# Optimization experiments

Hardware: AMD Instinct MI355X
Metric: run time of the kernel (lower is better)

Reference implementation:

```python
"""Hybrid decoder trunk: DEPTH interleaved layers over a shared residual stream.

Layer i uses token mixer (i mod 2): even layers use a causal multi-scale pooling
mixer (PoolFormer style), odd layers use MoBA block-sparse attention with partial
rotary. Every layer then cross-attends (4 heads) into fixed memory tokens and
applies a squared-ReLU MLP. Every sub-layer is sandwich-normalised:
x <- x + RMSNorm_post(f(RMSNorm_pre(x))).

Inputs:  x (BATCH, SEQ, D_MODEL), mem (BATCH, 256, D_MODEL), per-layer weights.
Output:  (BATCH, SEQ, D_MODEL).
"""
import jax, jax.numpy as jnp
from jax import lax

D_MODEL = 1024
BATCH = 8
SEQ = 2048
DEPTH = 4

N_MEM = 256
N_MIXERS = 2
N_POOL_LAYERS = (DEPTH + 1) // 2
N_MOBA_LAYERS = DEPTH // 2
POOL_GROUPS = 4
POOL_WINDOWS = (2, 4, 8, 16)
POOL_GW = D_MODEL // POOL_GROUPS
MOBA_HEADS = 8
HEAD_DIM = D_MODEL // MOBA_HEADS
ROT_DIM = HEAD_DIM // 4
ROPE_THETA = 500000.0
MOBA_BLOCK = 256
MOBA_TOPK = 3
Q_CHUNK = 16
MEM_HEADS = 4
MEM_HEAD_DIM = D_MODEL // MEM_HEADS
D_FF = 4 * D_MODEL
RMS_EPS = 1e-6
N_NORMS = 6


def rms_norm(x, g):
    xf = x.astype(jnp.float32)
    y = xf * lax.rsqrt(jnp.mean(xf * xf, axis=-1, keepdims=True) + RMS_EPS)
    return (y * g.astype(jnp.float32)).astype(x.dtype)


def apply_partial_rope(x, cos, sin):
    half = ROT_DIM // 2
    xr = x[..., :ROT_DIM].astype(jnp.float32)
    x1, x2 = xr[..., :half], xr[..., half:]
    rot = jnp.concatenate([x1 * cos - x2 * sin, x2 * cos + x1 * sin], axis=-1)
    return jnp.concatenate([rot.astype(x.dtype), x[..., ROT_DIM:]], axis=-1)


def pool_mixer(h, w_in, w_group, scale):
    b, s, _ = h.shape
    u = (h @ w_in).reshape(b, s, POOL_GROUPS, POOL_GW)
    uf = u.astype(jnp.float32)
    cs = jnp.concatenate([jnp.zeros((b, 1, POOL_GROUPS, POOL_GW), jnp.float32),
                          jnp.cumsum(uf, axis=1)], axis=1)
    t = jnp.arange(s)
    outs = []
    for g, w in enumerate(POOL_WINDOWS):
        csg = cs[:, :, g]
        cs_lo = jnp.concatenate([jnp.zeros((b, w - 1, POOL_GW), jnp.float32), csg],
                                axis=1)[:, :s]
        win_sum = csg[:, 1:] - cs_lo
        cnt = jnp.minimum(t + 1, w).astype(jnp.float32)[None, :, None]
        outs.append(win_sum / cnt - uf[:, :, g])
    pooled = jnp.stack(outs, axis=2).astype(h.dtype)
    y = jnp.einsum('bsgc,gcd->bsgd', pooled, w_group).reshape(b, s, D_MODEL)
    return y * scale


def moba_attention(h, w_qkv, w_o, cos, sin):
    b, s, _ = h.shape
    qkv = (h @ w_qkv).reshape(b, s, 3, MOBA_HEADS, HEAD_DIM)
    q = jnp.transpose(qkv[:, :, 0], (0, 2, 1, 3))
    k = jnp.transpose(qkv[:, :, 1], (0, 2, 1, 3))
    v = jnp.transpose(qkv[:, :, 2], (0, 2, 1, 3))
    q = apply_partial_rope(q, cos, sin) * (HEAD_DIM ** -0.5)
    k = apply_partial_rope(k, cos, sin)
    n_blk = -(-s // MOBA_BLOCK)
    pad = n_blk * MOBA_BLOCK - s
    kb = jnp.pad(k, ((0, 0), (0, 0), (0, pad), (0, 0))).reshape(
        b, MOBA_HEADS, n_blk, MOBA_BLOCK, HEAD_DIM)
    vb = jnp.pad(v, ((0, 0), (0, 0), (0, pad), (0, 0))).reshape(
        b, MOBA_HEADS, n_blk, MOBA_BLOCK, HEAD_DIM)
    k_mean = jnp.mean(kb.astype(jnp.float32), axis=3)
    k_sel = min(MOBA_TOPK, n_blk)
    bi = jnp.arange(b)[:, None, None, None]
    hi = jnp.arange(MOBA_HEADS)[None, :, None, None]
    blk_ids = jnp.arange(n_blk)
    key_off = jnp.arange(MOBA_BLOCK)

    def chunk(c):
        start = c * Q_CHUNK
        qc = lax.dynamic_slice_in_dim(q, start, Q_CHUNK, axis=2)
        qpos = start + jnp.arange(Q_CHUNK)
        qblk = start // MOBA_BLOCK
        gate = jnp.einsum('bhqd,bhnd->bhqn', qc.astype(jnp.float32), k_mean)
        gate = jnp.where(blk_ids < qblk, gate, -jnp.inf)
        _, sel = lax.top_k(gate, k_sel)
        valid = sel < qblk
        ks = kb[bi, hi, sel]
        vs = vb[bi, hi, sel]
        s_sel = jnp.einsum('bhqd,bhqrkd->bhqrk', qc, ks).astype(jnp.float32)
        s_sel = jnp.where(valid[..., None], s_sel, -jnp.inf).reshape(
            b, MOBA_HEADS, Q_CHUNK, k_sel * MOBA_BLOCK)
        k_own = lax.dynamic_index_in_dim(kb, qblk, axis=2, keepdims=False)
        v_own = lax.dynamic_index_in_dim(vb, qblk, axis=2, keepdims=False)
        s_own = jnp.einsum('bhqd,bhkd->bhqk', qc, k_own).astype(jnp.float32)
        own_pos = qblk * MOBA_BLOCK + key_off
        s_own = jnp.where(own_pos[None, :] <= qpos[:, None], s_own, -jnp.inf)
        p = jax.nn.softmax(jnp.concatenate([s_sel, s_own], axis=-1), axis=-1).astype(v.dtype)
        p_sel = p[..., :k_sel * MOBA_BLOCK].reshape(b, MOBA_HEADS, Q_CHUNK, k_sel, MOBA_BLOCK)
        p_own = p[..., k_sel * MOBA_BLOCK:]
        return (jnp.einsum('bhqrk,bhqrkd->bhqd', p_sel, vs)
                + jnp.einsum('bhqk,bhkd->bhqd', p_own, v_own))

    o = lax.map(chunk, jnp.arange(s // Q_CHUNK))
    o = jnp.transpose(o, (1, 0, 3, 2, 4)).reshape(b, s, D_MODEL)
    return o @ w_o


def memory_cross_attention(h, mem_n, w_q, w_kv, w_o):
    b, s, _ = h.shape
    m = mem_n.shape[1]
    q = (h @ w_q).reshape(b, s, MEM_HEADS, MEM_HEAD_DIM)
    kv = (mem_n @ w_kv).reshape(b, m, 2, MEM_HEADS, MEM_HEAD_DIM)
    k, v = kv[:, :, 0], kv[:, :, 1]
    sc = jnp.einsum('bshd,bmhd->bhsm', q, k).astype(jnp.float32) * (MEM_HEAD_DIM ** -0.5)
    p = jax.nn.softmax(sc, axis=-1).astype(v.dtype)
    o = jnp.einsum('bhsm,bmhd->bshd', p, v).reshape(b, s, D_MODEL)
    return o @ w_o


def sq_relu_mlp(h, w1, w2):
    a = jax.nn.relu(h @ w1)
    return (a * a) @ w2


def setup_inputs(seed: int = 0) -> dict:
    key = jax.random.key(seed)
    ks = jax.random.split(key, 16)
    f32 = jnp.float32

    def w(k, shape, fan_in):
        return jax.random.normal(k, shape, f32) * (fan_in ** -0.5)

    return {
        "x": jax.random.normal(ks[0], (BATCH, SEQ, D_MODEL), f32),
        "mem": jax.random.normal(ks[1], (BATCH, N_MEM, D_MODEL), f32),
        "norm_gains": 1.0 + 0.02 * jax.random.normal(ks[2], (DEPTH, N_NORMS, D_MODEL), f32),
        "mem_norm": 1.0 + 0.02 * jax.random.normal(ks[3], (DEPTH, D_MODEL), f32),
        "pool_w_in": w(ks[4], (N_POOL_LAYERS, D_MODEL, D_MODEL), D_MODEL),
        "pool_w_group": w(ks[5], (N_POOL_LAYERS, POOL_GROUPS, POOL_GW, POOL_GW), POOL_GW),
        "pool_scale": 1.0 + 0.1 * jax.random.normal(ks[6], (N_POOL_LAYERS, D_MODEL), f32),
        "moba_w_qkv": w(ks[7], (N_MOBA_LAYERS, D_MODEL, 3 * D_MODEL), D_MODEL),
        "moba_w_o": w(ks[8], (N_MOBA_LAYERS, D_MODEL, D_MODEL), D_MODEL),
        "xa_w_q": w(ks[9], (DEPTH, D_MODEL, D_MODEL), D_MODEL),
        "xa_w_kv": w(ks[10], (DEPTH, D_MODEL, 2 * D_MODEL), D_MODEL),
        "xa_w_o": w(ks[11], (DEPTH, D_MODEL, D_MODEL), D_MODEL),
        "mlp_w1": w(ks[12], (DEPTH, D_MODEL, D_FF), D_MODEL),
        "mlp_w2": w(ks[13], (DEPTH, D_FF, D_MODEL), D_FF),
    }


def reference(x, mem, norm_gains, mem_norm, pool_w_in, pool_w_group, pool_scale,
              moba_w_qkv, moba_w_o, xa_w_q, xa_w_kv, xa_w_o, mlp_w1, mlp_w2):
    s = x.shape[1]
    pos = jnp.arange(s, dtype=jnp.float32)
    inv_freq = ROPE_THETA ** (-jnp.arange(0, ROT_DIM, 2, dtype=jnp.float32) / ROT_DIM)
    ang = pos[:, None] * inv_freq[None, :]
    cos, sin = jnp.cos(ang), jnp.sin(ang)
    for i in range(DEPTH):
        j = i // N_MIXERS
        hn = rms_norm(x, norm_gains[i, 0])
        if i % N_MIXERS == 0:
            y = pool_mixer(hn, pool_w_in[j], pool_w_group[j], pool_scale[j])
        else:
            y = moba_attention(hn, moba_w_qkv[j], moba_w_o[j], cos, sin)
        x = x + rms_norm(y, norm_gains[i, 1])
        mem_n = rms_norm(mem, mem_norm[i])
        y = memory_cross_attention(rms_norm(x, norm_gains[i, 2]), mem_n,
                                   xa_w_q[i], xa_w_kv[i], xa_w_o[i])
        x = x + rms_norm(y, norm_gains[i, 3])
        y = sq_relu_mlp(rms_norm(x, norm_gains[i, 4]), mlp_w1[i], mlp_w2[i])
        x = x + rms_norm(y, norm_gains[i, 5])
    return x
```

## Files before the change

### kernel.hip

```cpp
#include <hip/hip_runtime.h>
#include <hip/hip_cooperative_groups.h>
#include <cstdio>
#include <cstdint>
namespace cg = cooperative_groups;

#ifndef PROBE
#define PROBE 0
#endif
#ifndef MULTI_LAUNCH
#define MULTI_LAUNCH 0
#endif

#define LAS __attribute__((address_space(3)))
typedef _Float16 f16;
typedef _Float16 h8 __attribute__((ext_vector_type(8)));
typedef _Float16 h4 __attribute__((ext_vector_type(4)));
typedef _Float16 h2 __attribute__((ext_vector_type(2)));
typedef short s16x4 __attribute__((ext_vector_type(4)));
typedef float f32x2 __attribute__((ext_vector_type(2)));
typedef float f32x4 __attribute__((ext_vector_type(4)));
typedef float f32x16 __attribute__((ext_vector_type(16)));
typedef unsigned u32x4 __attribute__((ext_vector_type(4)));
typedef unsigned u32x2 __attribute__((ext_vector_type(2)));

// ... 85 lines not shown
    const float qs = (which == 0) ? g.cscale : 1.f;
    float ksum[2][8];
#pragma unroll
    for (int bj = 0; bj < 2; ++bj)
#pragma unroll
      for (int e = 0; e < 8; ++e) ksum[bj][e] = 0.f;
#pragma unroll
    for (int ai = 0; ai < 2; ++ai)
#pragma unroll
      for (int m = 0; m < 4; ++m) {
        const int row = row0 + ai * HALF + m * 16;
        f16* rowp = g.O + (size_t)row * g.ldc + col0;
        float cv[8], sv[8];
        if (dorope) {
          const float* rp = g.rope + (size_t)(row & (SEQ - 1)) * 16 + 8 * (fq & 1);
          const f32x4 c0 = *(const f32x4*)rp, c1 = *(const f32x4*)(rp + 4), s0 = *(const f32x4*)(rp + SEQ * 16), s1 = *(const f32x4*)(rp + SEQ * 16 + 4);
          const float sg = (fq < 2) ? -1.f : 1.f;
#pragma unroll
          for (int e = 0; e < 4; ++e) { cv[e] = c0[e]; cv[4 + e] = c1[e]; sv[e] = s0[e] * sg; sv[4 + e] = s1[e] * sg; }
        }
#pragma unroll
        for (int bj = 0; bj < 2; ++bj) {
          float v[8];
#pragma unroll
          for (int e = 0; e < 4; ++e) { v[e] = acc[ai][bj][m][0][e]; v[4 + e] = acc[ai][bj][m][1][e]; }
          if (dorope) {
#pragma unroll
            for (int e = 0; e < 8; ++e) { const float p = __shfl_xor(v[e], 32); v[e] = v[e] * cv[e] + p * sv[e]; }
          }
          if (which == 1) {
#pragma unroll
            for (int e = 0; e < 8; ++e) ksum[bj][e] += v[e];
          }
          u32x4 w;
          w.x = pk_f16(v[0] * qs, v[1] * qs); w.y = pk_f16(v[2] * qs, v[3] * qs); w.z = pk_f16(v[4] * qs, v[5] * qs); w.w = pk_f16(v[6] * qs, v[7] * qs);
          *(u32x4*)(rowp + bj * HALF) = w;
        }
      }
    if (which == 1 && g.kmean) {
      const int b = u.pm >> 3, blk = u.pm & 7;
#pragma unroll
      for (int bj = 0; bj < 2; ++bj) {
        const int head = 2 * (u.pn & 3) + bj;
        float* kp = g.kmean + ((size_t)((b * 8 + head) * 8 + blk)) * 128 + wc * 32 + 8 * fq;
#pragma unroll
        for (int e = 0; e < 8; ++e) {
          float s = ksum[bj][e];
          s += __shfl_xor(s, 1); s += __shfl_xor(s, 2); s += __shfl_xor(s, 4); s += __shfl_xor(s, 8);
          if (fr == 0) atomicAdd(kp + e, s);
        }
      }
    }
  }
}

__device__ __forceinline__ void gemm_phase(LAS unsigned char* lds, const GemmDesc& g, int G, int c, const int tid) {
  const int wid = __builtin_amdgcn_readfirstlane(tid >> 6), lane = tid & 63, wr = wid >> 2, wc = wid & 3, fr = lane & 15, fq = lane >> 4;
  const int K = g.K, nt = K / BK;
  unsigned voffA[2], voffB[2];
#pragma unroll
  for (int i = 0; i < 2; ++i) { int R, C; stage_rc(tid * 16 + i * 8192, R, C); const int Rb = (R & ~31) + perm32(R & 31);
    voffA[i] = (unsigned)(R * g.lda + C) * 2u; voffB[i] = (unsigned)(Rb * g.ldb + C) * 2u; }
  const size_t kstep = (size_t)(BK * 2);
  const size_t hstepA = (size_t)HALF * g.lda * 2, hstepB = (size_t)HALF * g.ldb * 2;
  const size_t tstepA = 2 * hstepA, tstepB = 2 * hstepB;
  const unsigned ldsw = (unsigned)wid * 1024u;
  const int aoff = lds_byte(wr * 64 + fr, fq * 8), boff = lds_byte(wc * 32 + fr, fq * 8);
#define UA(u) ((size_t)(u).pm * tstepA + (g.mode == GM_GROUPED ? (size_t)(u).pn * 512 : 0))
#define UB(u) ((size_t)(g.mode == GM_KVM ? (((u).pm >> 3) * 8 + (u).pn) : (u).pn) * tstepB)
#define PG8_SA(b, h) (((b) * 2 + (h)) * HTB)
#define PG8_SB(b, h) ((4 + (b) * 2 + (h)) * HTB)
#define PG8_STAGE(bufoff, gbase, voff) do { _Pragma("unroll") for (int _i = 0; _i < 2; ++_i) \
    __builtin_amdgcn_global_load_lds((const unsigned*)((const char*)(gbase) + (voff)[_i]), (LAS unsigned*)(lds + (bufoff) + ldsw + _i * 8192), 16, 0, 0); } while (0)
#define PG8_LDA(dst, b, h) do { _Pragma("unroll") for (int m = 0; m < 4; ++m) _Pragma("unroll") for (int k = 0; k < 2; ++k) dst[m][k] = *(const LAS h8*)(lds + PG8_SA(b, h) + aoff + m * 2048 + k * 1024); } while (0)
#define PG8_LDB(dst, b, h) do { _Pragma("unroll") for (int n = 0; n < 2; ++n) _Pragma("unroll") for (int k = 0; k < 2; ++k) dst[n][k] = *(const LAS h8*)(lds + PG8_SB(b, h) + boff + n * 2048 + k * 1024); } while (0)
#define PG8_MMA(ai, bj, At, Bt) do { __builtin_amdgcn_s_setprio(1); _Pragma("unroll") for (int m = 0; m < 4; ++m) _Pragma("unroll") for (int n = 0; n < 2; ++n) _Pragma("unroll") for (int k = 0; k < 2; ++k) \
    acc[ai][bj][m][n] = __builtin_amdgcn_mfma_f32_16x16x32_f16(Bt[n][k], At[m][k], acc[ai][bj][m][n], 0, 0, 0); __builtin_amdgcn_s_setprio(0); } while (0)
#define PG8_WAIT_V(n) asm volatile("s_waitcnt vmcnt(" #n ")" ::: "memory")
#define PG8_WAIT_L(n) asm volatile("s_waitcnt lgkmcnt(" #n ")" ::: "memory")
#define PG8_BAR __builtin_amdgcn_s_barrier()
#define PG8_SCHED __builtin_amdgcn_sched_barrier(0)
  Unit cur, nxt; int ui = 0;
  if (!sched_next(g, G, c, 0, cur)) return;
  f32x4 acc[2][2][4][2];
#pragma unroll
  for (int a = 0; a < 2; ++a)
#pragma unroll
    for (int b = 0; b < 2; ++b)
#pragma unroll
      for (int m = 0; m < 4; ++m)
#pragma unroll
        for (int n = 0; n < 2; ++n) acc[a][b][m][n] = (f32x4){0.f, 0.f, 0.f, 0.f};
  h8 At[4][2], B0[2][2], B1[2][2];
  const char* cA = (const char*)g.A + UA(cur); const char* cB = (const char*)g.Bt + UB(cur);
  PG8_STAGE(PG8_SB(0, 0), cB, voffB); PG8_STAGE(PG8_SB(0, 1), cB + hstepB, voffB); PG8_STAGE(PG8_SA(0, 0), cA, voffA); PG8_STAGE(PG8_SA(0, 1), cA + hstepA, voffA);
  if (wr == 1) PG8_BAR;
  PG8_WAIT_V(2); PG8_BAR;
  PG8_STAGE(PG8_SB(1, 0), cB + kstep, voffB); PG8_STAGE(PG8_SA(1, 0), cA + kstep, voffA); PG8_STAGE(PG8_SB(1, 1), cB + hstepB + kstep, voffB);
  PG8_WAIT_V(6); PG8_BAR;
  for (;;) {
    const bool has_next = sched_next(g, G, c, ui + 1, nxt);
    const char* nA = has_next ? (const char*)g.A + UA(nxt) : cA; const char* nB = has_next ? (const char*)g.Bt + UB(nxt) : cB;
    for (int t = 0; t < nt; t += 2) {
      const bool last = (t == nt - 2);
      const char* a1 = cA + (size_t)(t + 1) * kstep;
      const char* a2 = last ? nA : cA + (size_t)(t + 2) * kstep; const char* b2 = last ? nB : cB + (size_t)(t + 2) * kstep;
      const char* a3 = a2 + kstep; const char* b3 = b2 + kstep;
      PG8_LDB(B0, 0, 0); PG8_LDB(B1, 0, 1); PG8_SCHED; PG8_LDA(At, 0, 0); PG8_STAGE(PG8_SA(1, 1), a1 + hstepA, voffA);
      PG8_WAIT_V(8); PG8_WAIT_L(0); PG8_BAR; PG8_MMA(0, 0, At, B0); PG8_MMA(0, 1, At, B1); PG8_BAR; PG8_SCHED;
      PG8_LDA(At, 0, 1); PG8_STAGE(PG8_SB(0, 0), b2, voffB); PG8_STAGE(PG8_SB(0, 1), b2 + hstepB, voffB); PG8_STAGE(PG8_SA(0, 0), a2, voffA);
      PG8_WAIT_V(8); PG8_WAIT_L(0); PG8_BAR; PG8_MMA(1, 0, At, B0); PG8_MMA(1, 1, At, B1); PG8_BAR; PG8_SCHED;
      PG8_LDB(B0, 1, 0); PG8_LDB(B1, 1, 1); PG8_SCHED; PG8_LDA(At, 1, 0); PG8_STAGE(PG8_SA(0, 1), a2 + hstepA, voffA);
      PG8_WAIT_V(8); PG8_WAIT_L(0); PG8_BAR; PG8_MMA(0, 0, At, B0); PG8_MMA(0, 1, At, B1); PG8_BAR; PG8_SCHED;
      PG8_LDA(At, 1, 1); PG8_STAGE(PG8_SB(1, 0), b3, voffB); PG8_STAGE(PG8_SB(1, 1), b3 + hstepB, voffB); PG8_STAGE(PG8_SA(1, 0), a3, voffA);
      PG8_WAIT_V(8); PG8_WAIT_L(0); PG8_BAR; PG8_MMA(1, 0, At, B0); PG8_MMA(1, 1, At, B1); PG8_BAR; PG8_SCHED;
    }
    if (wr == 0) PG8_BAR;
    gemm_epilogue(acc, g, cur, wr, wc, fr, fq);
    if (!has_next) break;
#pragma unroll
    for (int a = 0; a < 2; ++a)
#pragma unroll
      for (int b = 0; b < 2; ++b)
#pragma unroll
        for (int m = 0; m < 4; ++m)
#pragma unroll
          for (int n = 0; n < 2; ++n) acc[a][b][m][n] = (f32x4){0.f, 0.f, 0.f, 0.f};
    cur = nxt; cA = nA; cB = nB; ++ui;
    if (wr == 1) PG8_BAR;
  }
  PG8_WAIT_V(0);
  PG8_BAR;
#undef UA
#undef UB
#undef PG8_SA
#undef PG8_SB
#undef PG8_STAGE
#undef PG8_LDA
#undef PG8_LDB
#undef PG8_MMA
#undef PG8_WAIT_V
#undef PG8_WAIT_L
#undef PG8_BAR
#undef PG8_SCHED
}

__device__ __forceinline__ s16x4 vtr(const LAS unsigned char* p) { return __builtin_amdgcn_ds_read_tr16_b64_v4i16((LAS s16x4*)p); }

template <int HD, bool MOBA>
__device__ __forceinline__ void attn_unit(LAS unsigned char* lds, const f16* Qg, int ldq, const f16* Kg, const f16* Vg, int ldkv,
                                          f16* Og, int ldo, int qb, const float* kmg, const int tid) {
  constexpr int KS = HD * 2 + 16, VS = 320, KT_BYTES = 64 * KS, VT_BYTES = 64 * VS;
  constexpr int NSTEP = HD / 16, NPASS = HD / 128, KCH = HD / 8, KPT = 64 * KCH / 512, VPT = 2;
  LAS unsigned char* Kl = lds; LAS unsigned char* Vl = lds + KT_BYTES; LAS float* kml = (LAS float*)(lds + KT_BYTES + VT_BYTES);
  const int lane = tid & 63, wid = __builtin_amdgcn_readfirstlane(tid >> 6), r32 = lane & 31, hi = lane >> 5;
  const float NEG = -INFINITY;
  constexpr bool QREG = (HD == 128);
  constexpr int NQF = QREG ? NSTEP : 1;
  h8 qf[NQF];
  const f16* qrow = Qg + (size_t)(wid * 32 + r32) * ldq + hi * 8;
  if (QREG) {
#pragma unroll
    for (int s = 0; s < NQF; ++s) qf[s] = *(const h8*)(qrow + s * 16); }
  unsigned selmask = 0;
  if (MOBA) {
    for (int idx = tid; idx < qb * 128; idx += 512) kml[idx] = kmg[idx];
    __syncthreads();
    float gate[7];
#pragma unroll
    for (int j = 0; j < 7; ++j) {
      gate[j] = NEG;
      if (j < qb) {
        float a = 0.f;
#pragma unroll
        for (int s = 0; s < NSTEP; ++s) {
          const f32x4 k0 = *(const LAS f32x4*)(kml + j * 128 + s * 16 + hi * 8), k1 = *(const LAS f32x4*)(kml + j * 128 + s * 16 + hi * 8 + 4);
          a += (float)qf[s][0] * k0[0] + (float)qf[s][1] * k0[1] + (float)qf[s][2] * k0[2] + (float)qf[s][3] * k0[3]
             + (float)qf[s][4] * k1[0] + (float)qf[s][5] * k1[1] + (float)qf[s][6] * k1[2] + (float)qf[s][7] * k1[3];
        }
        a += __shfl_xor(a, 32);
        gate[j] = a;
      }
    }
    if (qb <= 3) selmask = (1u << qb) - 1u;
    else {
#pragma unroll
      for (int rnd = 0; rnd < 3; ++rnd) {
        float best = NEG; int bi = 0;
#pragma unroll
        for (int j = 0; j < 7; ++j) { const bool ok = (j < qb) && !((selmask >> j) & 1u) && (gate[j] > best); if (ok) { best = gate[j]; bi = j; } }
        selmask |= 1u << bi;
      }
    }
  }
  const int NT = MOBA ? 4 * (qb + 1) : 4;
  const LAS unsigned char* kb = Kl + r32 * KS + hi * 16;
  const LAS unsigned char* vb = Vl + (((lane & 15) >> 2) + 4 * hi) * VS + (16 * ((lane >> 4) & 1) + 4 * (lane & 3)) * 2;
#pragma unroll 1
  for (int pass = 0; pass < NPASS; ++pass) {
    f32x16 o[4];
#pragma unroll
    for (int d = 0; d < 4; ++d)
#pragma unroll
      for (int r = 0; r < 16; ++r) o[d][r] = 0.f;
    float m_run = NEG, l_run = 0.f;
    u32x4 kreg[KPT], vreg[VPT];
#define ATT_KEY0(t) (MOBA ? (((t) < 4 ? qb : (((t) - 4) >> 2)) * 256 + ((t) & 3) * 64) : (t) * 64)
#define ATT_LOAD(t) do { const int key0_ = ATT_KEY0(t); \
      _Pragma("unroll") for (int i = 0; i < KPT; ++i) { const int id = tid + 512 * i, row = id / KCH, ch = id % KCH; kreg[i] = *(const u32x4*)(Kg + (size_t)(key0_ + row) * ldkv + ch * 8); } \
      _Pragma("unroll") for (int i = 0; i < VPT; ++i) { const int id = tid + 512 * i, row = id >> 4, ch = id & 15; vreg[i] = *(const u32x4*)(Vg + pass * 128 + (size_t)(key0_ + row) * ldkv + ch * 8); } } while (0)
    ATT_LOAD(0);
#pragma unroll 1
    for (int t = 0; t < NT; ++t) {
#pragma unroll
      for (int i = 0; i < KPT; ++i) { const int id = tid + 512 * i, row = id / KCH, ch = id % KCH; *(LAS u32x4*)(Kl + row * KS + ch * 16) = kreg[i]; }
#pragma unroll
      for (int i = 0; i < VPT; ++i) { const int id = tid + 512 * i, row = id >> 4, ch = id & 15; *(LAS u32x4*)(Vl + row * VS + ch * 16) = vreg[i]; }
      __syncthreads();
      if (t + 1 < NT) ATT_LOAD(t + 1);
      const int blk = MOBA ? (t < 4 ? qb : ((t - 4) >> 2)) : 0, kt = t & 3;
      const bool own = MOBA && (t < 4);
      bool need = true;
      if (MOBA) { if (own) need = (kt <= (wid >> 1)); else need = (__ballot((selmask >> blk) & 1u) != 0ull); }
      if (need) {
        f32x16 p0, p1;
#pragma unroll
        for (int r = 0; r < 16; ++r) { p0[r] = 0.f; p1[r] = 0.f; }
        const f16* qr = qrow; if (!QREG) asm volatile("" : "+v"(qr));
#pragma unroll
        for (int s = 0; s < NSTEP; ++s) {
          const h8 k0 = *(const LAS h8*)(kb + s * 32), k1 = *(const LAS h8*)(kb + 32 * KS + s * 32);
          const h8 q = QREG ? qf[QREG ? s : 0] : *(const h8*)(qr + s * 16);
          p0 = __builtin_amdgcn_mfma_f32_32x32x16_f16(k0, q, p0, 0, 0, 0);
          p1 = __builtin_amdgcn_mfma_f32_32x32x16_f16(k1, q, p1, 0, 0, 0);
        }
        if (MOBA) {
          if (own) {
            const int qpos = wid * 32 + r32, kbase = kt * 64 + 4 * hi;
#pragma unroll
            for (int r = 0; r < 16; ++r) { const int kv = kbase + (r & 3) + 8 * (r >> 2); if (kv > qpos) p0[r] = NEG; if (kv + 32 > qpos) p1[r] = NEG; }
          } else if (!((selmask >> blk) & 1u)) {
#pragma unroll
            for (int r = 0; r < 16; ++r) { p0[r] = NEG; p1[r] = NEG; }
          }
        }
        float mx = fmaxf(p0[0], p1[0]);
#pragma unroll
        for (int r = 1; r < 16; ++r) mx = fmaxf(mx, fmaxf(p0[r], p1[r]));
        mx = fmaxf(mx, __shfl_xor(mx, 32));
        const float m_new = fmaxf(m_run, mx);
        const float alpha = __builtin_amdgcn_exp2f(m_run - m_new);
        m_run = m_new;
        float ps = 0.f;
#pragma unroll
        for (int r = 0; r < 16; ++r) { p0[r] = __builtin_amdgcn_exp2f(p0[r] - m_new); p1[r] = __builtin_amdgcn_exp2f(p1[r] - m_new); ps += p0[r] + p1[r]; }
        l_run = l_run * alpha + ps;
#pragma unroll
        for (int d = 0; d < 4; ++d)
#pragma unroll
          for (int r = 0; r < 16; ++r) o[d][r] *= alpha;
        h8 pf[4];
        { u32x4 w;
          w.x = pk_f16(p0[0], p0[1]); w.y = pk_f16(p0[2], p0[3]); w.z = pk_f16(p0[4], p0[5]); w.w = pk_f16(p0[6], p0[7]); pf[0] = __builtin_bit_cast(h8, w);
          w.x = pk_f16(p0[8], p0[9]); w.y = pk_f16(p0[10], p0[11]); w.z = pk_f16(p0[12], p0[13]); w.w = pk_f16(p0[14], p0[15]); pf[1] = __builtin_bit_cast(h8, w);
          w.x = pk_f16(p1[0], p1[1]); w.y = pk_f16(p1[2], p1[3]); w.z = pk_f16(p1[4], p1[5]); w.w = pk_f16(p1[6], p1[7]); pf[2] = __builtin_bit_cast(h8, w);
          w.x = pk_f16(p1[8], p1[9]); w.y = pk_f16(p1[10], p1[11]); w.z = pk_f16(p1[12], p1[13]); w.w = pk_f16(p1[14], p1[15]); pf[3] = __builtin_bit_cast(h8, w); }
#pragma unroll
        for (int d = 0; d < 4; ++d)
#pragma unroll
          for (int s = 0; s < 4; ++s) {
            const s16x4 lo = vtr(vb + (16 * s) * VS + d * 64), hh = vtr(vb + (16 * s + 8) * VS + d * 64);
            typedef short s16x8 __attribute__((ext_vector_type(8)));
            const s16x8 av = {lo[0], lo[1], lo[2], lo[3], hh[0], hh[1], hh[2], hh[3]};
            o[d] = __builtin_amdgcn_mfma_f32_32x32x16_f16(__builtin_bit_cast(h8, av), pf[s], o[d], 0, 0, 0);
          }
      }
      __syncthreads();
    }
#undef ATT_LOAD
#undef ATT_KEY0
    const float l = l_run + __shfl_xor(l_run, 32);
    const float inv = 1.0f / l;
    f16* orow = Og + (size_t)(wid * 32 + r32) * ldo + pass * 128 + 4 * hi;
#pragma unroll
    for (int d = 0; d < 4; ++d)
#pragma unroll
      for (int rg = 0; rg < 4; ++rg) {
        u32x2 w; w.x = pk_f16(o[d][4 * rg] * inv, o[d][4 * rg + 1] * inv); w.y = pk_f16(o[d][4 * rg + 2] * inv, o[d][4 * rg + 3] * inv);
        *(u32x2*)(orow + 32 * d + 8 * rg) = w;
      }
  }
}


#define XB_TMO      128
#define XB_XCNT(j)  (256  + 64 * (j))
#define XB_XSUB(j)  (1280 + 64 * (j))
#define XB_XGEN(j)  (2304 + 64 * (j))
#define XB_TOP      3328
#define XB_TOPGEN   3392
#define XCD_BAR_WORDS 3456
#define XB_SPIN_CAP (1u << 22)
__device__ __forceinline__ unsigned xb_ld(unsigned* p)              { return __hip_atomic_load(p, __ATOMIC_RELAXED, __HIP_MEMORY_SCOPE_AGENT); }
__device__ __forceinline__ unsigned xb_add(unsigned* p, unsigned v) { return __hip_atomic_fetch_add(p, v, __ATOMIC_RELAXED, __HIP_MEMORY_SCOPE_AGENT); }
__device__ __forceinline__ unsigned xb_xcc_id() { return (unsigned)__builtin_amdgcn_s_getreg((3 << 11) | 20) & 0xFu; }
#define XB_SPIN(cond, bar) do { unsigned _sp = 0; while (cond) { __builtin_amdgcn_s_sleep(1); \
    if ((++_sp & 255u) == 0u) { if (xb_ld(&(bar)[XB_TMO])) break; if (_sp > XB_SPIN_CAP) { atomicAdd(&(bar)[XB_TMO], 1u); break; } } } } while (0)
struct XcdBarrier { unsigned* bar; unsigned x; volatile LAS unsigned* st; };
__device__ __forceinline__ XcdBarrier xcd_barrier_post(unsigned* bar, volatile LAS unsigned* st) {
  XcdBarrier b; b.bar = bar; b.x = xb_xcc_id(); b.st = st;
  if (threadIdx.x == 0) (void)xb_add(&bar[XB_XCNT(b.x)], 1u);
  return b;
}
__device__ __forceinline__ void xcd_barrier_complete(unsigned* bar, unsigned x, unsigned& nloc, unsigned& nx) {
  const unsigned G = gridDim.x * gridDim.y * gridDim.z;
  unsigned sum, cnt, mine, sp = 0u;
  for (;;) {
    sum = 0u; cnt = 0u; mine = 0u;
#pragma unroll
    for (unsigned j = 0; j < 16; ++j) { const unsigned c = xb_ld(&bar[XB_XCNT(j)]); sum += c; cnt += (c > 0u) ? 1u : 0u; mine = (j == x) ? c : mine; }
    if (sum == G) break;
    __builtin_amdgcn_s_sleep(1);
    if ((++sp & 255u) == 0u) { if (xb_ld(&bar[XB_TMO])) break; if (sp > XB_SPIN_CAP) { atomicAdd(&bar[XB_TMO], 1u); break; } }
  }
  nloc = mine > 0u ? mine : 1u; nx = cnt > 0u ? cnt : 1u;
}
__device__ __forceinline__ void xcd_barrier(const XcdBarrier& b) {
  asm volatile("s_waitcnt vmcnt(0)" ::: "memory");
  __syncthreads();
  if (threadIdx.x == 0) {
    unsigned* bar = b.bar;
    __builtin_amdgcn_s_waitcnt(0);
    unsigned nloc = b.st[0], nx = b.st[1];
    if (nloc == 0u) { xcd_barrier_complete(bar, b.x, nloc, nx); b.st[0] = nloc; b.st[1] = nx; }
    const unsigned old = xb_add(&bar[XB_XSUB(b.x)], 1u);
    const unsigned gen = old / nloc;
    if (old + 1u == (gen + 1u) * nloc) {
      __builtin_amdgcn_fence(__ATOMIC_RELEASE, "agent");
      asm volatile("s_waitcnt vmcnt(0)" ::: "memory");
      const unsigned og = xb_add(&bar[XB_TOP], 1u);
      const unsigned tg = og / nx;
      if (og + 1u == (tg + 1u) * nx) xb_add(&bar[XB_TOPGEN], 1u);
      else XB_SPIN(xb_ld(&bar[XB_TOPGEN]) == tg, bar);
      __builtin_amdgcn_fence(__ATOMIC_ACQUIRE, "agent");
      xb_add(&bar[XB_XGEN(b.x)], 1u);
      asm volatile("s_waitcnt vmcnt(0)" ::: "memory");
    } else {
      XB_SPIN(xb_ld(&bar[XB_XGEN(b.x)]) == gen, bar);
      __builtin_amdgcn_fence(__ATOMIC_ACQUIRE, "agent");
      asm volatile("s_waitcnt vmcnt(0)" ::: "memory");
    }
  }
  __syncthreads();
}

__device__ __forceinline__ void ew_phase(int vcu, int G, int wave, int lane, const float* xin, float* X, f16* R1, const float* gpost, const float* gpre) {
  f32x4 gp[4], gq[4];
#pragma unroll
  for (int j = 0; j < 4; ++j) { gp[j] = gpost ? *(const f32x4*)(gpost + lane * 4 + 256 * j) : (f32x4){0.f, 0.f, 0.f, 0.f}; gq[j] = gpre ? *(const f32x4*)(gpre + lane * 4 + 256 * j) : (f32x4){0.f, 0.f, 0.f, 0.f}; }
  for (int m = vcu * 8 + wave; m < M; m += G * 8) {
    const float* xr = (xin ? xin : X) + (size_t)m * DM + lane * 4;
    f16* rr = R1 + (size_t)m * DM + lane * 4;
    f32x4 xv[4];
#pragma unroll
    for (int j = 0; j < 4; ++j) xv[j] = *(const f32x4*)(xr + 256 * j);
    if (gpost) {
      f32x4 yv[4]; float ss = 0.f;
#pragma unroll
      for (int j = 0; j < 4; ++j) { const h4 y = *(const h4*)(rr + 256 * j); yv[j] = (f32x4){(float)y[0], (float)y[1], (float)y[2], (float)y[3]}; ss += yv[j][0] * yv[j][0] + yv[j][1] * yv[j][1] + yv[j][2] * yv[j][2] + yv[j][3] * yv[j][3]; }
      const float rstd = 1.0f / sqrtf(wave_sum(ss) * (1.0f / DM) + RMS_EPS);
#pragma unroll
      for (int j = 0; j < 4; ++j) xv[j] = xv[j] + yv[j] * rstd * gp[j];
    }
    float* xo = X + (size_t)m * DM + lane * 4;
#pragma unroll
    for (int j = 0; j < 4; ++j) *(f32x4*)(xo + 256 * j) = xv[j];
    if (gpre) {
      float ss = 0.f;
#pragma unroll
      for (int j = 0; j < 4; ++j) ss += xv[j][0] * xv[j][0] + xv[j][1] * xv[j][1] + xv[j][2] * xv[j][2] + xv[j][3] * xv[j][3];
      const float rstd = 1.0f / sqrtf(wave_sum(ss) * (1.0f / DM) + RMS_EPS);
#pragma unroll
      for (int j = 0; j < 4; ++j) { const f32x4 h = xv[j] * rstd * gq[j]; u32x2 w; w.x = pk_f16(h[0], h[1]); w.y = pk_f16(h[2], h[3]); *(u32x2*)(rr + 256 * j) = w; }
    }
  }
}

__device__ __forceinline__ void pool_phase(int vcu, int G, const f16* U, f16* P, const int tid) {
  for (int id = vcu * 512 + tid; id < (M / 16) * 128; id += G * 512) {
    const int chunk = id & 127, run = id >> 7, grp = chunk >> 5, w = 2 << grp;
    const int row0 = run * 16, t0 = row0 & (SEQ - 1);
    const f16* up = U + (size_t)row0 * DM + chunk * 8;
    f16* pp = P + (size_t)row0 * DM + chunk * 8;
    float sum[8];
#pragma unroll
    for (int e = 0; e < 8; ++e) sum[e] = 0.f;
    for (int k = 1; k < w; ++k) {
      if (t0 - k >= 0) { const h8 v = *(const h8*)(up - (size_t)k * DM);
#pragma unroll
        for (int e = 0; e < 8; ++e) sum[e] += (float)v[e]; }
    }
    for (int i = 0; i < 16; ++i) {
      const int t = t0 + i;
      const h8 cur = *(const h8*)(up + (size_t)i * DM);
      const float rc = 1.0f / (float)(t + 1 < w ? t + 1 : w);
      float o[8];
#pragma unroll
      for (int e = 0; e < 8; ++e) { sum[e] += (float)cur[e]; o[e] = sum[e] * rc - (float)cur[e]; }
      u32x4 wv; wv.x = pk_f16(o[0], o[1]); wv.y = pk_f16(o[2], o[3]); wv.z = pk_f16(o[4], o[5]); wv.w = pk_f16(o[6], o[7]);
      *(u32x4*)(pp + (size_t)i * DM) = wv;
      if (t - w + 1 >= 0) { const h8 old = *(const h8*)(up + (size_t)(i - w + 1) * DM);
#pragma unroll
        for (int e = 0; e < 8; ++e) sum[e] -= (float)old[e]; }
    }
  }
}

__device__ __forceinline__ void conv_matrix(const float* W, int K, int N, f16* WT, int ldk, LAS float* scr, int gw, int NGW, int lane) {
  const int nblk = N / 32, nitems = (K / 64) * nblk;
  for (int item = gw; item < nitems; item += NGW) {
    const int kb = item / nblk, nb = item % nblk, k0 = 64 * kb, n0 = 32 * nb;
#pragma unroll 8
    for (int i = 0; i < 32; ++i) { const int kk = 2 * i + (lane >> 5); scr[kk * 33 + (lane & 31)] = W[(size_t)(k0 + kk) * N + n0 + (lane & 31)]; }
    asm volatile("s_waitcnt lgkmcnt(0)" ::: "memory");
    const int c = lane & 7;
#pragma unroll
    for (int j = 0; j < 4; ++j) { const int n = (lane >> 3) + 8 * j; const LAS float* s = scr + (8 * c) * 33 + n;
      u32x4 o; o.x = pk_f16(s[0 * 33], s[1 * 33]); o.y = pk_f16(s[2 * 33], s[3 * 33]); o.z = pk_f16(s[4 * 33], s[5 * 33]); o.w = pk_f16(s[6 * 33], s[7 * 33]);
      *(u32x4*)(WT + (size_t)(n0 + n) * ldk + k0 + 8 * c) = o; }
    asm volatile("s_waitcnt lgkmcnt(0)" ::: "memory");
  }
}

__device__ const double INV_FREQ[16] = {
  1.0, 0.44036660267178046, 0.19392274474868576, 0.08539710028576561, 0.03760603093086393, 0.016560440080994446,
  0.007292664737217109, 0.003211445994752591, 0.001414213562373095, 0.000622772421914596, 0.0002742481756762073,
  0.00012076973741146504, 5.318295896944988e-05, 2.341999896140934e-05, 1.031338537721246e-05, 4.5416704806078695e-06 };

struct Args { const float* in[14]; float* out; unsigned char* ws; int ph_lo, ph_hi; };

__device__ __forceinline__ void conv_layer(const Args& a, int i, LAS float* scr, int gw, int NGW, int lane) {
  unsigned char* wb = a.ws + WS_W; const int j = i >> 1;
  if ((i & 1) == 0) {
    conv_matrix(a.in[4] + (size_t)j * DM * DM, DM, DM, (f16*)(wb + WP_IN), DM, scr, gw, NGW, lane);
    for (int g = 0; g < 4; ++g) conv_matrix(a.in[5] + (size_t)(j * 4 + g) * 65536, 256, 256, (f16*)(wb + WP_GRP) + g * 65536, 256, scr, gw, NGW, lane);
    conv_matrix(a.in[9] + (size_t)i * DM * DM, DM, DM, (f16*)(wb + WP_XQ), DM, scr, gw, NGW, lane);
    conv_matrix(a.in[11] + (size_t)i * DM * DM, DM, DM, (f16*)(wb + WP_XO), DM, scr, gw, NGW, lane);
    conv_matrix(a.in[12] + (size_t)i * DM * DFF, DM, DFF, (f16*)(wb + WP_W1), DM, scr, gw, NGW, lane);
    conv_matrix(a.in[13] + (size_t)i * DFF * DM, DFF, DM, (f16*)(wb + WP_W2), DFF, scr, gw, NGW, lane);
  } else {
    conv_matrix(a.in[7] + (size_t)j * DM * 3 * DM, DM, 3 * DM, (f16*)(wb + WM_QKV), DM, scr, gw, NGW, lane);
    conv_matrix(a.in[8] + (size_t)j * DM * DM, DM, DM, (f16*)(wb + WM_O), DM, scr, gw, NGW, lane);
    conv_matrix(a.in[9] + (size_t)i * DM * DM, DM, DM, (f16*)(wb + WM_XQ), DM, scr, gw, NGW, lane);
    conv_matrix(a.in[11] + (size_t)i * DM * DM, DM, DM, (f16*)(wb + WM_XO), DM, scr, gw, NGW, lane);
    conv_matrix(a.in[12] + (size_t)i * DM * DFF, DM, DFF, (f16*)(wb + WM_W1), DM, scr, gw, NGW, lane);
    conv_matrix(a.in[13] + (size_t)i * DFF * DM, DFF, DM, (f16*)(wb + WM_W2), DFF, scr, gw, NGW, lane);
  }
}

constexpr int NPHASE = 2 + 11 * DEPTH;

__global__ void __launch_bounds__(512, 2) mega_fwd(Args a) {
  extern __shared__ __attribute__((aligned(16))) unsigned char lds_raw[];
  LAS unsigned char* lds = (LAS unsigned char*)lds_raw;
  const int G = gridDim.x, bx = blockIdx.x;
  const int vcu = (G % 8 == 0) ? (bx % 8) * (G / 8) + bx / 8 : bx;
  const int NGW = G * 8;
  unsigned char* ws = a.ws;
  float* X = a.out;
  f16* R1 = (f16*)(ws + WS_R1);
  f16* BIG = (f16*)(ws + WS_BIG);
  f16* KVM = (f16*)(ws + WS_KVM);
  float* KMEAN = (float*)(ws + WS_KMEAN);
  float* ROPE = (float*)(ws + WS_ROPE);
  const float* gains = a.in[2];

  volatile LAS unsigned* MISC = (volatile LAS unsigned*)(lds + 131072);
  if (threadIdx.x < 16) MISC[threadIdx.x] = 0u;
  __syncthreads();
  const XcdBarrier xbar = xcd_barrier_post((unsigned*)(ws + WS_BAR), MISC + 8);
#pragma unroll 1
  for (int ph = a.ph_lo; ph < a.ph_hi; ++ph) {
    if (ph > a.ph_lo) {
      if (ph == a.ph_lo + 1) cg::this_grid().sync();
      else xcd_barrier(xbar);
    }
    int tid = threadIdx.x; asm volatile("" : "+v"(tid));
    const int lane = tid & 63, wave = __builtin_amdgcn_readfirstlane(tid >> 6), gw = vcu * 8 + wave;
    LAS float* scr = (LAS float*)(lds + wave * 16384);
    enum { K_NONE, K_GEMM, K_EW, K_POOL, K_MOBA, K_XATT, K_PRO };
    int kind = K_NONE;
    GemmDesc g; g.A = nullptr; g.Bt = nullptr; g.lda = DM; g.ldb = DM; g.K = DM; g.nM = M / BM; g.nN = 4; g.mode = GM_NORMAL;
    g.epi = EPI_F16; g.act = 0; g.O = nullptr; g.ldc = DM; g.colscale = nullptr; g.cscale = 1.f; g.rope = ROPE; g.kmean = KMEAN;
    const float* ew_post = nullptr; const float* ew_pre = nullptr; int li = 0; bool conv23 = false;
    if (ph == 0) kind = K_PRO;
    else if (ph == 1) {
      kind = K_GEMM; g.A = BIG; g.Bt = BIG + 8 * MiB; g.nM = 32; g.nN = 8; g.mode = GM_KVM; g.O = KVM; g.ldc = 2048;
    } else {
      li = (ph - 2) / 11; const int s = (ph - 2) % 11; const bool moba = (li & 1) != 0;
      const f16* wl = (const f16*)(ws + WS_W);
      const float* gl = gains + (size_t)li * 6 * DM;
      switch (s) {
        case 0:
          kind = K_GEMM; g.A = R1;
          if (!moba) { g.Bt = wl + WP_IN / 2; g.O = BIG; }
          else { g.Bt = wl + WM_QKV / 2; g.nN = 12; g.O = BIG; g.ldc = 3 * DM; g.epi = EPI_QKV; g.cscale = 0.08838834764831845f * LOG2E; g.kmean = KMEAN + (size_t)(li >> 1) * 65536; }
          break;
        case 1: kind = moba ? K_MOBA : K_POOL; break;
        case 2:
          kind = K_GEMM; g.O = R1;
          if (!moba) { g.A = BIG + 16 * MiB; g.Bt = wl + WP_GRP / 2; g.ldb = 256; g.K = 256; g.mode = GM_GROUPED; g.colscale = a.in[6] + (size_t)(li >> 1) * DM; }
          else { g.A = BIG + 48 * MiB; g.Bt = wl + WM_O / 2; }
          break;
        case 3: kind = K_EW; ew_post = gl + 1 * DM; ew_pre = gl + 2 * DM; break;
        case 4: kind = K_GEMM; g.A = R1; g.Bt = wl + (moba ? WM_XQ : WP_XQ) / 2; g.O = BIG; g.cscale = 0.0625f * LOG2E; break;
        case 5: kind = K_XATT; break;
        case 6: kind = K_GEMM; g.A = BIG + 16 * MiB; g.Bt = wl + (moba ? WM_XO : WP_XO) / 2; g.O = R1; break;
        case 7: kind = K_EW; ew_post = gl + 3 * DM; ew_pre = gl + 4 * DM; break;
        case 8: kind = K_GEMM; g.A = R1; g.Bt = wl + (moba ? WM_W1 : WP_W1) / 2; g.nN = 16; g.O = BIG; g.ldc = DFF; g.act = 1; break;
        case 9: kind = K_GEMM; g.A = BIG; g.lda = DFF; g.Bt = wl + (moba ? WM_W2 : WP_W2) / 2; g.ldb = DFF; g.K = DFF; g.O = R1; break;
        default: kind = K_EW; ew_post = gl + 5 * DM; ew_pre = (li + 1 < DEPTH) ? gl + 6 * DM : nullptr; conv23 = (li == 1); break;
      }
    }

    if (kind == K_GEMM) {
#if PROBE == 1
#pragma unroll 1
      for (int rep = 0; rep < 2; ++rep) { gemm_phase(lds, g, G, bx, tid); __syncthreads(); g.kmean = nullptr; }
#else
      gemm_phase(lds, g, G, bx, tid);
#endif
    } else if (kind == K_EW) {
      ew_phase(vcu, G, wave, lane, nullptr, X, R1, ew_post, ew_pre);
      if (conv23) { conv_layer(a, 2, scr, gw, NGW, lane); conv_layer(a, 3, scr, gw, NGW, lane); }
    } else if (kind == K_POOL) {
      pool_phase(vcu, G, BIG, BIG + 16 * MiB, tid);
    } else if (kind == K_MOBA) {
      const float* km = KMEAN + (size_t)(li >> 1) * 65536;
#if PROBE == 2
      for (int rep = 0; rep < 2; ++rep)
#endif
      for (int uid = vcu; uid < 512; uid += G) {
        const int bh = (uid & 255) >> 2, qb = (uid < 256) ? (uid & 3) : 7 - (uid & 3), b = bh >> 3, h = bh & 7;
        const f16* base = BIG + (size_t)b * SEQ * 3 * DM + h * 128;
        attn_unit<128, true>(lds, base + (size_t)qb * 256 * 3 * DM, 3 * DM, base + DM, base + 2 * DM, 3 * DM,
                             BIG + 48 * MiB + (size_t)(b * SEQ + qb * 256) * DM + h * 128, DM, qb, km + (size_t)bh * 8 * 128, tid);
      }
    } else if (kind == K_XATT) {
#if PROBE == 2
      for (int rep = 0; rep < 2; ++rep)
#endif
      for (int uid = vcu; uid < 256; uid += G) {
        const int b = uid >> 5, h = (uid >> 3) & 3, qt = uid & 7;
        const f16* kv = KVM + (size_t)li * 2048 * 2048 + (size_t)b * NMEM * 2048 + h * 256;
        attn_unit<256, false>(lds, BIG + (size_t)(b * SEQ + qt * 256) * DM + h * 256, DM, kv, kv + DM, 2048,
                              BIG + 16 * MiB + (size_t)(b * SEQ + qt * 256) * DM + h * 256, DM, 0, nullptr, tid);
      }
    } else if (kind == K_PRO) {
      conv_layer(a, 0, scr, gw, NGW, lane); conv_layer(a, 1, scr, gw, NGW, lane);
      for (int i = 0; i < DEPTH; ++i) conv_matrix(a.in[10] + (size_t)i * DM * 2 * DM, DM, 2 * DM, BIG + 8 * MiB + (size_t)i * 2048 * DM, DM, scr, gw, NGW, lane);
      for (int r = gw; r < BATCH * NMEM; r += NGW) {
        const float* mr = a.in[1] + (size_t)r * DM + lane * 4; f32x4 v[4]; float ss = 0.f;
#pragma unroll
        for (int j = 0; j < 4; ++j) { v[j] = *(const f32x4*)(mr + 256 * j); ss += v[j][0] * v[j][0] + v[j][1] * v[j][1] + v[j][2] * v[j][2] + v[j][3] * v[j][3]; }
        const float rstd = 1.0f / sqrtf(wave_sum(ss) * (1.0f / DM) + RMS_EPS);
        for (int i = 0; i < DEPTH; ++i) {
          const float* gm = a.in[3] + (size_t)i * DM + lane * 4; f16* orow = BIG + ((size_t)i * 2048 + r) * DM + lane * 4;
#pragma unroll
          for (int j = 0; j < 4; ++j) { const f32x4 gg = *(const f32x4*)(gm + 256 * j); const f32x4 h = v[j] * rstd * gg; u32x2 w; w.x = pk_f16(h[0], h[1]); w.y = pk_f16(h[2], h[3]); *(u32x2*)(orow + 256 * j) = w; }
        }
      }
      for (int id = vcu * 512 + tid; id < SEQ * 16; id += G * 512) {
        const int pos = id >> 4, i = id & 15;
        const double rev = (double)pos * INV_FREQ[i] * 0.15915494309189535;
        const float fr = (float)(rev - (double)(long long)rev);
        ROPE[id] = __builtin_amdgcn_cosf(fr); ROPE[SEQ * 16 + id] = __builtin_amdgcn_sinf(fr);
      }
      for (int id = vcu * 512 + tid; id < 2 * 65536; id += G * 512) KMEAN[id] = 0.f;
      ew_phase(vcu, G, wave, lane, a.in[0], X, R1, nullptr, gains);
    }
    __syncthreads();
  }
}

extern "C" void kernel_launch(void* const* d_in, const int* in_sizes, int n_in, void* d_out, int out_size, void* d_ws, size_t ws_size, hipStream_t stream) {
  static int grid = 0;
  if (grid == 0) {
    int dev = 0, cus = 0, per_cu = 0;
    hipGetDevice(&dev);
    hipDeviceGetAttribute(&cus, hipDeviceAttributeMultiprocessorCount, dev);
    hipFuncSetAttribute((const void*)mega_fwd, hipFuncAttributeMaxDynamicSharedMemorySize, LDS_BYTES);
    hipOccupancyMaxActiveBlocksPerMultiprocessor(&per_cu, (const void*)mega_fwd, 512, LDS_BYTES);
    if (per_cu < 1) { fprintf(stderr, "occupancy query returned %d\n", per_cu); per_cu = 1; }
    (void)hipGetLastError();
    grid = cus;
    if (ws_size < WS_END) fprintf(stderr, "workspace too small: %zu\n", ws_size);
  }
  (void)hipMemsetAsync((char*)d_ws + WS_BAR, 0, XCD_BAR_WORDS * 4, stream);
  Args a{};
  for (int i = 0; i < 14; ++i) a.in[i] = (const float*)d_in[i];
  a.out = (float*)d_out; a.ws = (unsigned char*)d_ws;
#if MULTI_LAUNCH
  for (int ph = 0; ph < NPHASE; ++ph) { a.ph_lo = ph; a.ph_hi = ph + 1; hipLaunchKernelGGL(mega_fwd, dim3(grid), dim3(512), LDS_BYTES, stream, a); }
#else
  a.ph_lo = 0; a.ph_hi = NPHASE;
  void* args[] = {&a};
  hipError_t e = hipLaunchCooperativeKernel((const void*)mega_fwd, dim3(grid), dim3(512), args, LDS_BYTES, stream);
  if (e != hipSuccess) fprintf(stderr, "cooperative launch failed: %s (grid %d)\n", hipGetErrorString(e), grid);
#endif
}
```

Before: 3.105 ms.

## Double-buffer attention K/V tiles in LDS and rewrite weight conversion without LDS

The attention unit now keeps two LDS buffers for K/V tiles. The next tile is stored into the alternate buffer after compute, and the load two tiles ahead is issued early, which removes one barrier per iteration and overlaps global loads with MFMA work. The weight transpose/convert routine now reads columns straight into registers and writes f16 rows without an LDS scratch round-trip. It also staggers the starting item across matrices so wave work is balanced. Several probe-only repeat blocks are added, and LDS use for attention roughly doubles, which may reduce occupancy.

```diff
diff --git a/kernel.hip b/kernel.hip
--- a/kernel.hip
+++ b/kernel.hip
@@ -261,7 +261,8 @@
                                           f16* Og, int ldo, int qb, const float* kmg, const int tid) {
   constexpr int KS = HD * 2 + 16, VS = 320, KT_BYTES = 64 * KS, VT_BYTES = 64 * VS;
   constexpr int NSTEP = HD / 16, NPASS = HD / 128, KCH = HD / 8, KPT = 64 * KCH / 512, VPT = 2;
-  LAS unsigned char* Kl = lds; LAS unsigned char* Vl = lds + KT_BYTES; LAS float* kml = (LAS float*)(lds + KT_BYTES + VT_BYTES);
+  constexpr int BUFB = KT_BYTES + VT_BYTES;
+  LAS unsigned char* Kl = lds; LAS unsigned char* Vl = lds + KT_BYTES; LAS float* kml = (LAS float*)(lds + 2 * BUFB);
   const int lane = tid & 63, wid = __builtin_amdgcn_readfirstlane(tid >> 6), r32 = lane & 31, hi = lane >> 5;
   const float NEG = -INFINITY;
   constexpr bool QREG = (HD == 128);
@@ -303,8 +304,8 @@
     }
   }
   const int NT = MOBA ? 4 * (qb + 1) : 4;
-  const LAS unsigned char* kb = Kl + r32 * KS + hi * 16;
-  const LAS unsigned char* vb = Vl + (((lane & 15) >> 2) + 4 * hi) * VS + (16 * ((lane >> 4) & 1) + 4 * (lane & 3)) * 2;
+  const LAS unsigned char* kb0 = Kl + r32 * KS + hi * 16;
+  const LAS unsigned char* vb0 = Vl + (((lane & 15) >> 2) + 4 * hi) * VS + (16 * ((lane >> 4) & 1) + 4 * (lane & 3)) * 2;
 #pragma unroll 1
   for (int pass = 0; pass < NPASS; ++pass) {
     f32x16 o[4];
@@ -315,18 +316,20 @@
     float m_run = NEG, l_run = 0.f;
     u32x4 kreg[KPT], vreg[VPT];
 #define ATT_KEY0(t) (MOBA ? (((t) < 4 ? qb : (((t) - 4) >> 2)) * 256 + ((t) & 3) * 64) : (t) * 64)
-#define ATT_LOAD(t) do { const int key0_ = ATT_KEY0(t); \
-      _Pragma("unroll") for (int i = 0; i < KPT; ++i) { const int id = tid + 512 * i, row = id / KCH, ch = id % KCH; kreg[i] = *(const u32x4*)(Kg + (size_t)(key0_ + row) * ldkv + ch * 8); } \
-      _Pragma("unroll") for (int i = 0; i < VPT; ++i) { const int id = tid + 512 * i, row = id >> 4, ch = id & 15; vreg[i] = *(const u32x4*)(Vg + pass * 128 + (size_t)(key0_ + row) * ldkv + ch * 8); } } while (0)
+#define ATT_LOAD(t) do { const int key0_ = ATT_KEY0(t); int tid_ = tid; asm volatile("" : "+v"(tid_)); \
+      _Pragma("unroll") for (int i = 0; i < KPT; ++i) { const int id = tid_ + 512 * i, row = id / KCH, ch = id % KCH; kreg[i] = *(const u32x4*)(Kg + (size_t)(key0_ + row) * ldkv + ch * 8); } \
+      _Pragma("unroll") for (int i = 0; i < VPT; ++i) { const int id = tid_ + 512 * i, row = id >> 4, ch = id & 15; vreg[i] = *(const u32x4*)(Vg + pass * 128 + (size_t)(key0_ + row) * ldkv + ch * 8); } } while (0)
+#define ATT_STORE(bo) do { \
+      _Pragma("unroll") for (int i = 0; i < KPT; ++i) { const int id = tid + 512 * i, row = id / KCH, ch = id % KCH; *(LAS u32x4*)(Kl + (bo) + row * KS + ch * 16) = kreg[i]; } \
+      _Pragma("unroll") for (int i = 0; i < VPT; ++i) { const int id = tid + 512 * i, row = id >> 4, ch = id & 15; *(LAS u32x4*)(Vl + (bo) + row * VS + ch * 16) = vreg[i]; } } while (0)
     ATT_LOAD(0);
+    ATT_STORE(0);
+    if (NT > 1) ATT_LOAD(1);
+    __syncthreads();
 #pragma unroll 1
     for (int t = 0; t < NT; ++t) {
-#pragma unroll
-      for (int i = 0; i < KPT; ++i) { const int id = tid + 512 * i, row = id / KCH, ch = id % KCH; *(LAS u32x4*)(Kl + row * KS + ch * 16) = kreg[i]; }
-#pragma unroll
-      for (int i = 0; i < VPT; ++i) { const int id = tid + 512 * i, row = id >> 4, ch = id & 15; *(LAS u32x4*)(Vl + row * VS + ch * 16) = vreg[i]; }
-      __syncthreads();
-      if (t + 1 < NT) ATT_LOAD(t + 1);
+      const int bo = (t & 1) * BUFB;
+      const LAS unsigned char* kb = kb0 + bo; const LAS unsigned char* vb = vb0 + bo;
       const int blk = MOBA ? (t < 4 ? qb : ((t - 4) >> 2)) : 0, kt = t & 3;
       const bool own = MOBA && (t < 4);
       bool need = true;
@@ -384,9 +387,11 @@
             o[d] = __builtin_amdgcn_mfma_f32_32x32x16_f16(__builtin_bit_cast(h8, av), pf[s], o[d], 0, 0, 0);
           }
       }
+      if (t + 1 < NT) { ATT_STORE(BUFB - bo); if (t + 2 < NT) ATT_LOAD(t + 2); }
       __syncthreads();
     }
 #undef ATT_LOAD
+#undef ATT_STORE
 #undef ATT_KEY0
     const float l = l_run + __shfl_xor(l_run, 32);
     const float inv = 1.0f / l;
@@ -525,20 +530,24 @@
   }
 }
 
-__device__ __forceinline__ void conv_matrix(const float* W, int K, int N, f16* WT, int ldk, LAS float* scr, int gw, int NGW, int lane) {
-  const int nblk = N / 32, nitems = (K / 64) * nblk;
-  for (int item = gw; item < nitems; item += NGW) {
-    const int kb = item / nblk, nb = item % nblk, k0 = 64 * kb, n0 = 32 * nb;
-#pragma unroll 8
-    for (int i = 0; i < 32; ++i) { const int kk = 2 * i + (lane >> 5); scr[kk * 33 + (lane & 31)] = W[(size_t)(k0 + kk) * N + n0 + (lane & 31)]; }
-    asm volatile("s_waitcnt lgkmcnt(0)" ::: "memory");
-    const int c = lane & 7;
-#pragma unroll
-    for (int j = 0; j < 4; ++j) { const int n = (lane >> 3) + 8 * j; const LAS float* s = scr + (8 * c) * 33 + n;
-      u32x4 o; o.x = pk_f16(s[0 * 33], s[1 * 33]); o.y = pk_f16(s[2 * 33], s[3 * 33]); o.z = pk_f16(s[4 * 33], s[5 * 33]); o.w = pk_f16(s[6 * 33], s[7 * 33]);
-      *(u32x4*)(WT + (size_t)(n0 + n) * ldk + k0 + 8 * c) = o; }
-    asm volatile("s_waitcnt lgkmcnt(0)" ::: "memory");
-  }
+__device__ __forceinline__ void conv_matrix(const float* W, int K, int N, f16* WT, int ldk, int& off, int gw, int NGW, int lane) {
+  const int nblk = N / 64, nitems = (K / 64) * nblk;
+  int first = gw - (off % NGW); if (first < 0) first += NGW;
+  for (int item = first; item < nitems; item += NGW) {
+    const int kb = item / nblk, nb = item % nblk, k0 = 64 * kb, n = 64 * nb + lane;
+    const float* src = W + (size_t)k0 * N + n;
+    f16* dst = WT + (size_t)n * ldk + k0;
+#pragma unroll
+    for (int hb = 0; hb < 2; ++hb) {
+      float v[32];
+#pragma unroll
+      for (int j = 0; j < 32; ++j) v[j] = src[(size_t)(hb * 32 + j) * N];
+#pragma unroll
+      for (int q = 0; q < 4; ++q) { u32x4 o; o.x = pk_f16(v[8 * q], v[8 * q + 1]); o.y = pk_f16(v[8 * q + 2], v[8 * q + 3]); o.z = pk_f16(v[8 * q + 4], v[8 * q + 5]); o.w = pk_f16(v[8 * q + 6], v[8 * q + 7]);
+        *(u32x4*)(dst + hb * 32 + 8 * q) = o; }
+    }
+  }
+  off += nitems;
 }
 
 __device__ const double INV_FREQ[16] = {
@@ -548,7 +557,7 @@
 
 struct Args { const float* in[14]; float* out; unsigned char* ws; int ph_lo, ph_hi; };
 
-__device__ __forceinline__ void conv_layer(const Args& a, int i, LAS float* scr, int gw, int NGW, int lane) {
+__device__ __forceinline__ void conv_layer(const Args& a, int i, int& scr, int gw, int NGW, int lane) {
   unsigned char* wb = a.ws + WS_W; const int j = i >> 1;
   if ((i & 1) == 0) {
     conv_matrix(a.in[4] + (size_t)j * DM * DM, DM, DM, (f16*)(wb + WP_IN), DM, scr, gw, NGW, lane);
@@ -592,11 +601,15 @@
   for (int ph = a.ph_lo; ph < a.ph_hi; ++ph) {
     if (ph > a.ph_lo) {
       if (ph == a.ph_lo + 1) cg::this_grid().sync();
-      else xcd_barrier(xbar);
+      else { xcd_barrier(xbar);
+#if PROBE == 3
+        xcd_barrier(xbar); xcd_barrier(xbar);
+#endif
+      }
     }
     int tid = threadIdx.x; asm volatile("" : "+v"(tid));
     const int lane = tid & 63, wave = __builtin_amdgcn_readfirstlane(tid >> 6), gw = vcu * 8 + wave;
-    LAS float* scr = (LAS float*)(lds + wave * 16384);
+    int scr = 0;
     enum { K_NONE, K_GEMM, K_EW, K_POOL, K_MOBA, K_XATT, K_PRO };
     int kind = K_NONE;
     GemmDesc g; g.A = nullptr; g.Bt = nullptr; g.lda = DM; g.ldb = DM; g.K = DM; g.nM = M / BM; g.nN = 4; g.mode = GM_NORMAL;
@@ -641,8 +654,17 @@
 #endif
     } else if (kind == K_EW) {
       ew_phase(vcu, G, wave, lane, nullptr, X, R1, ew_post, ew_pre);
+#if PROBE == 4
+      if (ew_pre) { __syncthreads(); ew_phase(vcu, G, wave, lane, nullptr, X, R1, nullptr, ew_pre); }
+#endif
+#if PROBE == 5
+      for (int rep = 0; rep < 2; ++rep)
+#endif
       if (conv23) { conv_layer(a, 2, scr, gw, NGW, lane); conv_layer(a, 3, scr, gw, NGW, lane); }
     } else if (kind == K_POOL) {
+#if PROBE == 6
+      for (int rep = 0; rep < 2; ++rep)
+#endif
       pool_phase(vcu, G, BIG, BIG + 16 * MiB, tid);
     } else if (kind == K_MOBA) {
       const float* km = KMEAN + (size_t)(li >> 1) * 65536;
@@ -666,8 +688,14 @@
                               BIG + 16 * MiB + (size_t)(b * SEQ + qt * 256) * DM + h * 256, DM, 0, nullptr, tid);
       }
     } else if (kind == K_PRO) {
+#if PROBE == 5
+      for (int rep = 0; rep < 2; ++rep) {
+#else
+      {
+#endif
       conv_layer(a, 0, scr, gw, NGW, lane); conv_layer(a, 1, scr, gw, NGW, lane);
       for (int i = 0; i < DEPTH; ++i) conv_matrix(a.in[10] + (size_t)i * DM * 2 * DM, DM, 2 * DM, BIG + 8 * MiB + (size_t)i * 2048 * DM, DM, scr, gw, NGW, lane);
+      }
       for (int r = gw; r < BATCH * NMEM; r += NGW) {
         const float* mr = a.in[1] + (size_t)r * DM + lane * 4; f32x4 v[4]; float ss = 0.f;
 #pragma unroll
```

After: 2.972 ms. 1.04x faster.
